# Kernel tuning notes

Hardware: AMD Instinct MI355X
Metric: run time of the kernel (lower is better)

Reference implementation:

```python
import math
import jax, jax.numpy as jnp
from jax import lax
import numpy as np

D_MODEL = 1024
BATCH = 8
SEQ = 2048
DEPTH = 2

CHUNK = 64
Q_BLOCK = 128
EPS = 1e-6

MLA_HEADS = 8
MLA_NOPE = 64
MLA_ROPE = 32
MLA_V = 64
MLA_Q_RANK = 256
MLA_KV_RANK = 128
MLA_WIDTH = MLA_HEADS * MLA_V
MLA_QK_DIM = MLA_NOPE + MLA_ROPE
ROPE_THETA = 10000.0

FOX_HEADS = 8
FOX_HEAD_DIM = 64
FOX_WIDTH = FOX_HEADS * FOX_HEAD_DIM

S5_WIDTH = 512
S5_GROUP = 16
S5_GROUPS = S5_WIDTH // S5_GROUP
S5_STATE = 64
DT_MIN = 1e-3
DT_MAX = 1e-1

BRANCH_WIDTH = MLA_WIDTH + FOX_WIDTH + S5_WIDTH
IN_SPLITS = (MLA_Q_RANK, MLA_KV_RANK, MLA_ROPE,
             FOX_WIDTH, FOX_WIDTH, FOX_WIDTH, FOX_HEADS,
             S5_WIDTH,
             MLA_WIDTH, FOX_WIDTH, S5_WIDTH,
             D_MODEL, D_MODEL, D_MODEL)
IN_WIDTH = MLA_Q_RANK + MLA_KV_RANK + MLA_ROPE + 3 * FOX_WIDTH + FOX_HEADS + S5_WIDTH + BRANCH_WIDTH + 3 * D_MODEL


def rmsnorm(x, g):
    xf = x.astype(jnp.float32)
    y = xf * lax.rsqrt(jnp.mean(xf * xf, axis=-1, keepdims=True) + EPS)
    return (y * g.astype(jnp.float32)).astype(x.dtype)


def rope_tables(positions, dtype):
    inv = 1.0 / (ROPE_THETA ** (jnp.arange(0, MLA_ROPE, 2, dtype=jnp.float32) / MLA_ROPE))
    ang = positions.astype(jnp.float32)[..., None] * inv
    return jnp.cos(ang).astype(dtype)[:, :, None, :], jnp.sin(ang).astype(dtype)[:, :, None, :]


def apply_rope(x, cos, sin):
    x1, x2 = jnp.split(x, 2, axis=-1)
    return jnp.concatenate([x1 * cos - x2 * sin, x1 * sin + x2 * cos], axis=-1)


def swept_attention(q, k, v, scale, chunk_causal, cum_logf=None):
    S = q.shape[1]
    outs = []
    for i in range(S // Q_BLOCK):
        q0, q1 = i * Q_BLOCK, (i + 1) * Q_BLOCK
        kv_end = q1
        logits = jnp.einsum('bqhd,bkhd->bhqk', q[:, q0:q1], k[:, :kv_end]).astype(jnp.float32) * scale
        qpos = jnp.arange(q0, q1)[:, None]
        kpos = jnp.arange(kv_end)[None, :]
        if chunk_causal:
            allowed = (kpos // CHUNK) <= (qpos // CHUNK)
        else:
            allowed = kpos <= qpos
        if cum_logf is not None:
            c_q = jnp.transpose(cum_logf[:, q0:q1], (0, 2, 1))[..., :, None]
            c_k = jnp.transpose(cum_logf[:, :kv_end], (0, 2, 1))[..., None, :]
            logits = logits + (c_q - c_k)
        logits = jnp.where(allowed, logits, -jnp.inf)
        p = jax.nn.softmax(logits, axis=-1).astype(v.dtype)
        outs.append(jnp.einsum('bhqk,bkhd->bqhd', p, v[:, :kv_end]))
    return jnp.concatenate(outs, axis=1)


def mla_branch(cq, ckv, kpe, cos, sin, q_a_norm, w_q_up, kv_a_norm, w_kv_up, q_norm, k_norm):
    Bsz, S, _ = cq.shape
    q = (rmsnorm(cq, q_a_norm) @ w_q_up).reshape(Bsz, S, MLA_HEADS, MLA_QK_DIM)
    q_nope, q_pe = jnp.split(q, [MLA_NOPE], axis=-1)
    kv = (rmsnorm(ckv, kv_a_norm) @ w_kv_up).reshape(Bsz, S, MLA_HEADS, MLA_NOPE + MLA_V)
    k_nope, v = jnp.split(kv, [MLA_NOPE], axis=-1)
    k_pe = apply_rope(kpe[:, :, None, :], cos, sin)
    q = jnp.concatenate([q_nope, apply_rope(q_pe, cos, sin)], axis=-1)
    k = jnp.concatenate([k_nope, jnp.broadcast_to(k_pe, (Bsz, S, MLA_HEADS, MLA_ROPE))], axis=-1)
    q = rmsnorm(q, q_norm)
    k = rmsnorm(k, k_norm)
    y = swept_attention(q, k, v, 1.0 / math.sqrt(MLA_QK_DIM), chunk_causal=True)
    return y.reshape(Bsz, S, MLA_WIDTH)


def fox_branch(fq, fk, fv, ff, b_f, q_norm, k_norm):
    Bsz, S, _ = fq.shape
    q = rmsnorm(fq.reshape(Bsz, S, FOX_HEADS, FOX_HEAD_DIM), q_norm)
    k = rmsnorm(fk.reshape(Bsz, S, FOX_HEADS, FOX_HEAD_DIM), k_norm)
    v = fv.reshape(Bsz, S, FOX_HEADS, FOX_HEAD_DIM)
    log_f = jax.nn.log_sigmoid(ff.astype(jnp.float32) + b_f.astype(jnp.float32))
    cum = jnp.cumsum(log_f, axis=1)
    y = swept_attention(q, k, v, 1.0 / math.sqrt(FOX_HEAD_DIM), chunk_causal=False, cum_logf=cum)
    return y.reshape(Bsz, S, FOX_WIDTH)


def _ssm_combine(e1, e2):
    a1r, a1i, b1r, b1i = e1
    a2r, a2i, b2r, b2i = e2
    return (a2r * a1r - a2i * a1i,
            a2r * a1i + a2i * a1r,
            a2r * b1r - a2i * b1i + b2r,
            a2r * b1i + a2i * b1r + b2i)


def s5_branch(u, lam_re, lam_im, log_dt, b_re, b_im, c_re, c_im, d_skip, w_glu, b_glu):
    Bsz, S, _ = u.shape
    uf = u.astype(jnp.float32).reshape(Bsz, S, S5_GROUPS, S5_GROUP)
    dt = jnp.exp(log_dt.astype(jnp.float32))[:, None]
    lr = lam_re.astype(jnp.float32)
    li = lam_im.astype(jnp.float32)
    mag = jnp.exp(lr * dt)
    a_re = mag * jnp.cos(li * dt)
    a_im = mag * jnp.sin(li * dt)
    den = lr * lr + li * li
    f_re = ((a_re - 1.0) * lr + a_im * li) / den
    f_im = (a_im * lr - (a_re - 1.0) * li) / den
    br = b_re.astype(jnp.float32)
    bi = b_im.astype(jnp.float32)
    bb_re = f_re[..., None] * br - f_im[..., None] * bi
    bb_im = f_re[..., None] * bi + f_im[..., None] * br
    bu_re = jnp.einsum('bsgc,gnc->bsgn', uf, bb_re)
    bu_im = jnp.einsum('bsgc,gnc->bsgn', uf, bb_im)
    a_re_full = jnp.broadcast_to(a_re, bu_re.shape)
    a_im_full = jnp.broadcast_to(a_im, bu_re.shape)
    _, _, x_re, x_im = lax.associative_scan(_ssm_combine, (a_re_full, a_im_full, bu_re, bu_im), axis=1)
    y = (jnp.einsum('bsgn,gcn->bsgc', x_re, c_re.astype(jnp.float32))
         - jnp.einsum('bsgn,gcn->bsgc', x_im, c_im.astype(jnp.float32)))
    y = (y + d_skip.astype(jnp.float32).reshape(S5_GROUPS, S5_GROUP) * uf).reshape(Bsz, S, S5_WIDTH)
    z = jax.nn.gelu(y)
    z = z * jax.nn.sigmoid(z @ w_glu.astype(jnp.float32) + b_glu.astype(jnp.float32))
    return z.astype(u.dtype)


def hybrid_layer(x, cos, sin, norm_g, w_in,
                 mla_q_a_norm, mla_w_q_up, mla_kv_a_norm, mla_w_kv_up, mla_q_norm, mla_k_norm,
                 fox_b_f, fox_q_norm, fox_k_norm,
                 s5_lambda_re, s5_lambda_im, s5_log_dt, s5_b_re, s5_b_im, s5_c_re, s5_c_im,
                 s5_d, s5_w_glu, s5_b_glu, w_branch_out, w_out):
    h = rmsnorm(x, norm_g)
    proj = h @ w_in
    offsets = np.cumsum(IN_SPLITS)[:-1].tolist()
    (cq, ckv, kpe, fq, fk, fv, ff, s5u,
     g_mla, g_fox, g_s5, m_mla, m_fox, m_s5) = jnp.split(proj, offsets, axis=-1)

    y_mla = mla_branch(cq, ckv, kpe, cos, sin, mla_q_a_norm, mla_w_q_up,
                       mla_kv_a_norm, mla_w_kv_up, mla_q_norm, mla_k_norm)
    y_fox = fox_branch(fq, fk, fv, ff, fox_b_f, fox_q_norm, fox_k_norm)
    y_s5 = s5_branch(s5u, s5_lambda_re, s5_lambda_im, s5_log_dt, s5_b_re, s5_b_im,
                     s5_c_re, s5_c_im, s5_d, s5_w_glu, s5_b_glu)

    wo_mla, wo_fox, wo_s5 = jnp.split(w_branch_out, [MLA_WIDTH, MLA_WIDTH + FOX_WIDTH], axis=0)
    o_mla = (y_mla * jax.nn.silu(g_mla)) @ wo_mla
    o_fox = (y_fox * jax.nn.silu(g_fox)) @ wo_fox
    o_s5 = (y_s5 * jax.nn.silu(g_s5)) @ wo_s5
    merged = jax.nn.sigmoid(m_mla) * o_mla + jax.nn.sigmoid(m_fox) * o_fox + jax.nn.sigmoid(m_s5) * o_s5
    return x + merged @ w_out


def setup_inputs(seed: int = 0) -> dict:
    key = jax.random.key(seed)
    ks = jax.random.split(key, 32)
    f32 = jnp.float32

    def nrm(k, shape, scale):
        return jax.random.normal(k, shape, f32) * scale

    def gain(k, shape):
        return 1.0 + 0.02 * jax.random.normal(k, shape, f32)

    L = DEPTH
    x = jax.random.normal(ks[0], (BATCH, SEQ, D_MODEL), f32)
    start = jax.random.randint(ks[1], (BATCH, 1), 0, 4096, dtype=jnp.int32)
    positions = start + jnp.arange(SEQ, dtype=jnp.int32)[None, :]
    n_idx = jnp.arange(S5_STATE, dtype=f32)
    log_dt = jax.random.uniform(ks[17], (L, S5_GROUPS), f32, math.log(DT_MIN), math.log(DT_MAX))
    return {
        "x": x,
        "positions": positions,
        "norm_g": gain(ks[2], (L, D_MODEL)),
        "w_in": nrm(ks[3], (L, D_MODEL, IN_WIDTH), D_MODEL ** -0.5),
        "mla_q_a_norm": gain(ks[4], (L, MLA_Q_RANK)),
        "mla_w_q_up": nrm(ks[5], (L, MLA_Q_RANK, MLA_HEADS * MLA_QK_DIM), MLA_Q_RANK ** -0.5),
        "mla_kv_a_norm": gain(ks[6], (L, MLA_KV_RANK)),
        "mla_w_kv_up": nrm(ks[7], (L, MLA_KV_RANK, MLA_HEADS * (MLA_NOPE + MLA_V)), MLA_KV_RANK ** -0.5),
        "mla_q_norm": gain(ks[8], (L, MLA_QK_DIM)),
        "mla_k_norm": gain(ks[9], (L, MLA_QK_DIM)),
        "fox_b_f": 1.0 + 0.5 * jax.random.normal(ks[10], (L, FOX_HEADS), f32),
        "fox_q_norm": gain(ks[11], (L, FOX_HEAD_DIM)),
        "fox_k_norm": gain(ks[12], (L, FOX_HEAD_DIM)),
        "s5_lambda_re": -0.5 * (1.0 + 0.02 * jax.random.normal(ks[13], (L, S5_GROUPS, S5_STATE), f32)),
        "s5_lambda_im": math.pi * n_idx + 0.01 * jax.random.normal(ks[14], (L, S5_GROUPS, S5_STATE), f32),
        "s5_log_dt": log_dt,
        "s5_b_re": nrm(ks[15], (L, S5_GROUPS, S5_STATE, S5_GROUP), (2.0 * S5_GROUP) ** -0.5),
        "s5_b_im": nrm(ks[16], (L, S5_GROUPS, S5_STATE, S5_GROUP), (2.0 * S5_GROUP) ** -0.5),
        "s5_c_re": nrm(ks[18], (L, S5_GROUPS, S5_GROUP, S5_STATE), (2.0 * S5_STATE) ** -0.5),
        "s5_c_im": nrm(ks[19], (L, S5_GROUPS, S5_GROUP, S5_STATE), (2.0 * S5_STATE) ** -0.5),
        "s5_d": nrm(ks[20], (L, S5_WIDTH), 1.0),
        "s5_w_glu": nrm(ks[21], (L, S5_WIDTH, S5_WIDTH), S5_WIDTH ** -0.5),
        "s5_b_glu": nrm(ks[22], (L, S5_WIDTH), 0.02),
        "w_branch_out": nrm(ks[23], (L, BRANCH_WIDTH, D_MODEL), MLA_WIDTH ** -0.5),
        "w_out": nrm(ks[24], (L, D_MODEL, D_MODEL), D_MODEL ** -0.5),
    }


def reference(x, positions, norm_g, w_in,
              mla_q_a_norm, mla_w_q_up, mla_kv_a_norm, mla_w_kv_up, mla_q_norm, mla_k_norm,
              fox_b_f, fox_q_norm, fox_k_norm,
              s5_lambda_re, s5_lambda_im, s5_log_dt, s5_b_re, s5_b_im, s5_c_re, s5_c_im,
              s5_d, s5_w_glu, s5_b_glu, w_branch_out, w_out):
    cos, sin = rope_tables(positions, x.dtype)
    h = x
    for l in range(DEPTH):
        h = hybrid_layer(h, cos, sin, norm_g[l], w_in[l],
                         mla_q_a_norm[l], mla_w_q_up[l], mla_kv_a_norm[l], mla_w_kv_up[l],
                         mla_q_norm[l], mla_k_norm[l],
                         fox_b_f[l], fox_q_norm[l], fox_k_norm[l],
                         s5_lambda_re[l], s5_lambda_im[l], s5_log_dt[l], s5_b_re[l], s5_b_im[l],
                         s5_c_re[l], s5_c_im[l], s5_d[l], s5_w_glu[l], s5_b_glu[l],
                         w_branch_out[l], w_out[l])
    return h
```

## Files before the change

### kernel.hip

```cpp
#include <hip/hip_runtime.h>
#include <hip/hip_cooperative_groups.h>
#include <cstdint>
#include <cstdio>
namespace cg = cooperative_groups;

#ifndef MK_LAUNCHES
#define MK_LAUNCHES 1
#endif
#ifndef USE_XCD_BAR
#define USE_XCD_BAR 1
#endif

#define LAS __attribute__((address_space(3)))
typedef unsigned short bf16_t;
typedef short bf16x8 __attribute__((ext_vector_type(8)));
typedef short s16x4 __attribute__((ext_vector_type(4)));
typedef float f32x2 __attribute__((ext_vector_type(2)));
typedef float f32x4 __attribute__((ext_vector_type(4)));
typedef float f32x16 __attribute__((ext_vector_type(16)));
typedef unsigned u32x2 __attribute__((ext_vector_type(2)));
typedef unsigned u32x4 __attribute__((ext_vector_type(4)));

constexpr int T_ = 16384, S_ = 2048, NB_ = 8, DM = 1024, NL = 2;
constexpr int NPROJ = 2560;
constexpr int NIN = 7168;
constexpr int IN_SRC = 7080;
constexpr float EPS = 1e-6f;
constexpr float LOG2E = 1.4426950408889634f;
constexpr int NPH = 1 + 7 * NL;

constexpr size_t KiB = 1024, MiB = 1024 * 1024;
constexpr size_t WS_CTL = 0;
constexpr size_t WS_SS = 64 * KiB;
constexpr size_t WS_FF32 = 256 * KiB;
constexpr size_t WS_CUM = 768 * KiB;
constexpr size_t WS_TA = 1280 * KiB;
constexpr size_t WS_TBB = 1344 * KiB;
constexpr size_t WS_TC = 1856 * KiB;
constexpr size_t WS_SSQ = 2432 * KiB;
constexpr size_t WS_SSKV = 2560 * KiB;
constexpr size_t WS_E = 3 * MiB;
constexpr size_t WS_WQ = 7 * MiB;
constexpr size_t WS_WKV = WS_WQ + 768 * KiB;
constexpr size_t WS_WGLU = WS_WKV + 1 * MiB;
constexpr size_t WS_WBO = WS_WGLU + 1 * MiB;
constexpr size_t WS_WOUT = WS_WBO + 6 * MiB;
constexpr size_t WS_WIN = 20 * MiB;
constexpr size_t WS_XG = 48 * MiB;
constexpr size_t WS_PROJ = 80 * MiB;
constexpr size_t WS_QUP = 160 * MiB;
constexpr size_t WS_KVUP = 184 * MiB;
constexpr size_t WS_KM = 216 * MiB;
constexpr size_t WS_Z = 240 * MiB;
constexpr size_t WS_END = 256 * MiB;
static_assert(WS_WOUT + 4 * MiB <= WS_WIN && WS_WIN + 28 * MiB <= WS_XG, "ws map");

__device__ __forceinline__ unsigned pk_bf16(float lo, float hi) {
    typedef __bf16 b2 __attribute__((ext_vector_type(2)));
    f32x2 v = {lo, hi}; b2 b = __builtin_convertvector(v, b2); return __builtin_bit_cast(unsigned, b);
}
__device__ __forceinline__ float bf_lo(unsigned w) { return __uint_as_float(w << 16); }
__device__ __forceinline__ float bf_hi(unsigned w) { return __uint_as_float(w & 0xffff0000u); }
__device__ __forceinline__ float bf2f(bf16_t h) { return __uint_as_float(((unsigned)h) << 16); }
// ... 175 lines not shown
            for (int m = 0; m < 4; ++m) { const int row = row0 + ai * 128 + m * 16; const float r_ = rsqrtf(rs[ai][m] * (1.f / DM) + EPS); bf16_t* rp = P + (size_t)row * NPROJ + col0;
#pragma unroll
                for (int bj = 0; bj < 2; ++bj) { const f32x4 v0 = acc[ai][bj][m][0] * r_, v1 = acc[ai][bj][m][1] * r_;
                    u32x4 w; w.x = pk_bf16(v0[0], v0[1]); w.y = pk_bf16(v0[2], v0[3]); w.z = pk_bf16(v1[0], v1[1]); w.w = pk_bf16(v1[2], v1[3]);
                    *(u32x4*)(rp + bj * 128) = w;
                    if (u.pn == 1 && bj == 1 && wc == 1 && fq == 0) { float* f = ff32 + (size_t)row * 8; *(f32x4*)f = v0; *(f32x4*)(f + 4) = v1; } }
                if (u.pn < 2) {
                    const f32x4 a0 = acc[ai][0][m][0] * r_, a1 = acc[ai][0][m][1] * r_; float sq = (a0[0] * a0[0] + a0[1] * a0[1]) + (a0[2] * a0[2] + a0[3] * a0[3]) + (a1[0] * a1[0] + a1[1] * a1[1]) + (a1[2] * a1[2] + a1[3] * a1[3]);
                    if (u.pn == 0) { const f32x4 b0 = acc[ai][1][m][0] * r_, b1 = acc[ai][1][m][1] * r_; sq += (b0[0] * b0[0] + b0[1] * b0[1]) + (b0[2] * b0[2] + b0[3] * b0[3]) + (b1[0] * b1[0] + b1[1] * b1[1]) + (b1[2] * b1[2] + b1[3] * b1[3]); }
                    sq += __shfl_xor(sq, 16); sq += __shfl_xor(sq, 32);
                    if (fq == 0) atomicAdd(ssq + (u.pn == 0 ? 0 : NL * T_) + row, sq); } }
        return false;
    }
};

struct SchedUp { const char* P; const char* WQ; const char* WKV; int G, c;
    __device__ __forceinline__ bool next(int i, Unit& u) const {
        long L = (long)i * G + c; int pm, pn;
        if (G == 256) { if (c < 128 || i >= 4) return false; L = (long)i * 128 + (c - 128); }
        if (L < 256) { tile_at(L, 64, 4, pm, pn); u.A = P + (size_t)pm * 256 * NPROJ * 2 + 256 * 2; u.B = WKV + (size_t)pn * 256 * 256 * 2; u.kind = 1; }
        else { if (!tile_at(L - 256, 64, 3, pm, pn)) return false; u.A = P + (size_t)pm * 256 * NPROJ * 2; u.B = WQ + (size_t)pn * 256 * 256 * 2; u.kind = 0; }
        u.pm = pm; u.pn = pn; return true; }
};
struct SchedPlain { const char* A; size_t a_tile_bytes; const char* B; size_t b_tile_bytes; int nN, G, c;
    __device__ __forceinline__ bool next(int i, Unit& u) const {
        int pm, pn; if (!tile_at((long)i * G + c, 64, nN, pm, pn)) return false;
        u.A = A + (size_t)pm * a_tile_bytes; u.B = B + (size_t)pn * b_tile_bytes; u.pm = pm; u.pn = pn; u.kind = 0; return true; }
};
struct EpiUp { static constexpr bool PERM = true; bf16_t* QUP; bf16_t* KM; bf16_t* VM; const float* ssq;
    __device__ __forceinline__ bool operator()(f32x4 (&acc)[2][2][4][2], const Unit& u, int wr, int wc, int fr, int fq) const {
        const int row0 = u.pm * 256 + wr * 64 + fr, col0 = u.pn * 256 + wc * 32 + 8 * fq;
        float rs[2][4];
#pragma unroll
        for (int ai = 0; ai < 2; ++ai)
#pragma unroll
            for (int m = 0; m < 4; ++m) rs[ai][m] = ssq[(u.kind ? NL * T_ : 0) + row0 + ai * 128 + m * 16];
        const float inv = u.kind ? (1.f / 128) : (1.f / 256);
        bf16_t* dbase[2]; int dstr[2];
#pragma unroll
        for (int bj = 0; bj < 2; ++bj) { const int col = col0 + bj * 128;
            if (u.kind == 0) { dbase[bj] = QUP + col; dstr[bj] = 768; }
            else { const int hd = col >> 7, d = col & 127; if (d < 64) { dbase[bj] = KM + 96 * hd + d; dstr[bj] = 768; } else { dbase[bj] = VM + 64 * hd + (d - 64); dstr[bj] = 512; } } }
#pragma unroll
        for (int ai = 0; ai < 2; ++ai)
#pragma unroll
            for (int m = 0; m < 4; ++m) { const int row = row0 + ai * 128 + m * 16; const float r_ = rsqrtf(rs[ai][m] * inv + EPS);
#pragma unroll
                for (int bj = 0; bj < 2; ++bj) { const f32x4 v0 = acc[ai][bj][m][0] * r_, v1 = acc[ai][bj][m][1] * r_;
                    u32x4 w; w.x = pk_bf16(v0[0], v0[1]); w.y = pk_bf16(v0[2], v0[3]); w.z = pk_bf16(v1[0], v1[1]); w.w = pk_bf16(v1[2], v1[3]);
                    *(u32x4*)(dbase[bj] + (size_t)row * dstr[bj]) = w; } }
// ... 31 lines not shown
#pragma unroll
            for (int bj = 0; bj < 2; ++bj) { bv[bj][0] = *(const f32x4*)(bias + c0 + bj * 128); bv[bj][1] = *(const f32x4*)(bias + c0 + bj * 128 + 4); }
#pragma unroll
            for (int ai = 0; ai < 2; ++ai) {
                u32x4 yv[4][2];
#pragma unroll
                for (int m = 0; m < 4; ++m)
#pragma unroll
                    for (int bj = 0; bj < 2; ++bj) yv[m][bj] = *(const u32x4*)(Z + (size_t)(row0 + ai * 128 + m * 16) * 512 + c0 + bj * 128);
#pragma unroll
                for (int m = 0; m < 4; ++m) { const int row = row0 + ai * 128 + m * 16;
#pragma unroll
                    for (int bj = 0; bj < 2; ++bj) { const int c = c0 + bj * 128; const f32x4 v0 = acc[ai][bj][m][0] + bv[bj][0], v1 = acc[ai][bj][m][1] + bv[bj][1];
                        const u32x4 z = yv[m][bj];
                        u32x4 w;
                        w.x = pk_bf16(bf_lo(z.x) * sigmoidf_(v0[0]), bf_hi(z.x) * sigmoidf_(v0[1]));
                        w.y = pk_bf16(bf_lo(z.y) * sigmoidf_(v0[2]), bf_hi(z.y) * sigmoidf_(v0[3]));
                        w.z = pk_bf16(bf_lo(z.z) * sigmoidf_(v1[0]), bf_hi(z.z) * sigmoidf_(v1[1]));
                        w.w = pk_bf16(bf_lo(z.w) * sigmoidf_(v1[2]), bf_hi(z.w) * sigmoidf_(v1[3]));
                        *(u32x4*)(P + (size_t)row * NPROJ + c) = w; } }
            }
            return false;
        }
        float rs[2][4];
#pragma unroll
        for (int ai = 0; ai < 2; ++ai)
#pragma unroll
            for (int m = 0; m < 4; ++m) rs[ai][m] = ss[row0 + ai * 128 + m * 16];
#pragma unroll
        for (int ai = 0; ai < 2; ++ai) {
            u32x4 yv[4][2];
#pragma unroll
            for (int m = 0; m < 4; ++m) { const int row = row0 + ai * 128 + m * 16;
#pragma unroll
                for (int bj = 0; bj < 2; ++bj) { const int c = c0 + bj * 128;
                    const bf16_t* ysrc = (br == 0) ? (QUP + (size_t)row * 768 + 96 * (c >> 6) + (c & 63)) : (br == 1) ? (P + (size_t)row * NPROJ + 512 + c) : (P + (size_t)row * NPROJ + c);
                    yv[m][bj] = *(const u32x4*)ysrc; } }
#pragma unroll
            for (int m = 0; m < 4; ++m) { const int row = row0 + ai * 128 + m * 16; const float r_ = rsqrtf(rs[ai][m] * (1.f / DM) + EPS);
#pragma unroll
                for (int bj = 0; bj < 2; ++bj) { const int c = c0 + bj * 128;
                    const u32x4 y = yv[m][bj];
                    const f32x4 v0 = acc[ai][bj][m][0] * r_, v1 = acc[ai][bj][m][1] * r_;
                    u32x4 w;
                    w.x = pk_bf16(bf_lo(y.x) * siluf_(v0[0]), bf_hi(y.x) * siluf_(v0[1]));
                    w.y = pk_bf16(bf_lo(y.y) * siluf_(v0[2]), bf_hi(y.y) * siluf_(v0[3]));
                    w.z = pk_bf16(bf_lo(y.z) * siluf_(v1[0]), bf_hi(y.z) * siluf_(v1[1]));
                    w.w = pk_bf16(bf_lo(y.w) * siluf_(v1[2]), bf_hi(y.w) * siluf_(v1[3]));
                    *(u32x4*)(ABO + ((size_t)br * T_ + row) * 512 + c) = w; } }
        }
        return false;
    }
};
enum { MOP_KEEP = 0, MOP_STORE_O = 1, MOP_GATE_RMW = 2, MOP_STORE_S = 3, MOP_O_RMW = 4, MOP_FIRST = 8 };
struct SchedMerge { const char* ws; int l, G, c;
    __device__ __forceinline__ bool next(int i, Unit& u) const {
        const char* ABO = ws + WS_KVUP; const char* WBO = ws + WS_WBO + (size_t)l * 3 * 1024 * 512 * 2; const char* XG = ws + WS_XG; const char* WIN = ws + WS_WIN + (size_t)l * 2 * NIN * 512 * 2;
        int pm, pn; if (!tile_at((long)(i / 9) * G + c, 64, 4, pm, pn)) return false;
        const int j = i % 9; int typ, br, h = 0, op;
        if (G != 256 || !(c & 1)) { br = j / 3; const int s_ = j % 3; typ = s_ != 0; h = s_ - 1; op = s_ == 0 ? MOP_STORE_O : s_ == 1 ? MOP_KEEP : (MOP_GATE_RMW | (br == 0 ? MOP_FIRST : 0)); }
        else if (j < 2) { typ = 1; br = 2; h = j; op = j ? MOP_STORE_S : MOP_KEEP; }
        else { const int jj = j - 2, g = jj / 3, r = jj % 3; br = g;
            if (g == 2) { typ = 0; op = MOP_O_RMW; }
            else if (r == 0) { typ = 0; op = MOP_STORE_O; }
            else { typ = 1; h = r - 1; op = r == 1 ? MOP_KEEP : (MOP_GATE_RMW | (g == 0 ? MOP_FIRST : 0)); } }
        if (typ == 0) { u.A = ABO + ((size_t)br * T_ + (size_t)pm * 256) * 512 * 2; u.B = WBO + ((size_t)br * 1024 + (size_t)pn * 256) * 512 * 2; }
        else { u.A = XG + ((size_t)h * T_ + (size_t)pm * 256) * 512 * 2; u.B = WIN + ((size_t)h * NIN + 4096 + (size_t)br * 1024 + (size_t)pn * 256) * 512 * 2; }
        u.pm = pm; u.pn = pn; u.kind = op; return true;
    }
};
struct EpiMerge { static constexpr bool PERM = true; unsigned char* ws; int l, slot;
    __device__ __forceinline__ bool operator()(f32x4 (&acc)[2][2][4][2], const Unit& u, int wr, int wc, int fr, int fq) const {
        const int op = u.kind & 7; const bool first = (u.kind & MOP_FIRST) != 0;
        if (op == MOP_KEEP) return true;
        bf16_t* OSCR = (bf16_t*)(ws + WS_PROJ); bf16_t* MERGED = OSCR + (size_t)T_ * 1024; bf16_t* SCR2 = (bf16_t*)(ws + WS_Z) + (size_t)slot * 65536; const float* ss = (const float*)(ws + WS_SS) + (size_t)l * T_;
        const int rt0 = wr * 64 + fr, ct0 = wc * 32 + 8 * fq;
        const int row0 = u.pm * 256 + rt0, col0 = u.pn * 256 + ct0;
        if (op == MOP_STORE_O) {
#pragma unroll
            for (int ai = 0; ai < 2; ++ai)
#pragma unroll
                for (int m = 0; m < 4; ++m) { const size_t off = (size_t)(row0 + ai * 128 + m * 16) * 1024 + col0;
#pragma unroll
                    for (int bj = 0; bj < 2; ++bj) { const f32x4 v0 = acc[ai][bj][m][0], v1 = acc[ai][bj][m][1];
                        u32x4 w; w.x = pk_bf16(v0[0], v0[1]); w.y = pk_bf16(v0[2], v0[3]); w.z = pk_bf16(v1[0], v1[1]); w.w = pk_bf16(v1[2], v1[3]);
                        *(u32x4*)(OSCR + off + bj * 128) = w; } }
            return false;
        }
        if (op == MOP_O_RMW) {
#pragma unroll
            for (int qd = 0; qd < 4; ++qd) { const int ai = qd >> 1, m0 = (qd & 1) * 2;
                u32x4 sv[2][2], pv[2][2];
#pragma unroll
                for (int mm = 0; mm < 2; ++mm) { const int rr = ai * 128 + (m0 + mm) * 16; const size_t off = (size_t)(row0 + rr) * 1024 + col0;
#pragma unroll
                    for (int bj = 0; bj < 2; ++bj) { sv[mm][bj] = *(const u32x4*)(SCR2 + (size_t)(rt0 + rr) * 256 + ct0 + bj * 128); pv[mm][bj] = *(const u32x4*)(MERGED + off + bj * 128); } }
#pragma unroll
                for (int mm = 0; mm < 2; ++mm) { const int m = m0 + mm; const size_t off = (size_t)(row0 + ai * 128 + m * 16) * 1024 + col0;
#pragma unroll
                    for (int bj = 0; bj < 2; ++bj) { const f32x4 v0 = acc[ai][bj][m][0], v1 = acc[ai][bj][m][1]; const u32x4 g = sv[mm][bj], p = pv[mm][bj];
                        u32x4 w;
                        w.x = pk_bf16(bf_lo(p.x) + bf_lo(g.x) * v0[0], bf_hi(p.x) + bf_hi(g.x) * v0[1]); w.y = pk_bf16(bf_lo(p.y) + bf_lo(g.y) * v0[2], bf_hi(p.y) + bf_hi(g.y) * v0[3]);
                        w.z = pk_bf16(bf_lo(p.z) + bf_lo(g.z) * v1[0], bf_hi(p.z) + bf_hi(g.z) * v1[1]); w.w = pk_bf16(bf_lo(p.w) + bf_lo(g.w) * v1[2], bf_hi(p.w) + bf_hi(g.w) * v1[3]);
                        *(u32x4*)(MERGED + off + bj * 128) = w; } }
            }
            return false;
        }
        if (op == MOP_STORE_S) {
            float rs[2][4];
#pragma unroll
            for (int ai = 0; ai < 2; ++ai)
#pragma unroll
                for (int m = 0; m < 4; ++m) rs[ai][m] = ss[row0 + ai * 128 + m * 16];
#pragma unroll
            for (int ai = 0; ai < 2; ++ai)
#pragma unroll
                for (int m = 0; m < 4; ++m) { const int rr = ai * 128 + m * 16; const float r_ = rsqrtf(rs[ai][m] * (1.f / DM) + EPS);
#pragma unroll
                    for (int bj = 0; bj < 2; ++bj) { const f32x4 v0 = acc[ai][bj][m][0] * r_, v1 = acc[ai][bj][m][1] * r_;
                        u32x4 w; w.x = pk_bf16(sigmoidf_(v0[0]), sigmoidf_(v0[1])); w.y = pk_bf16(sigmoidf_(v0[2]), sigmoidf_(v0[3])); w.z = pk_bf16(sigmoidf_(v1[0]), sigmoidf_(v1[1])); w.w = pk_bf16(sigmoidf_(v1[2]), sigmoidf_(v1[3]));
                        *(u32x4*)(SCR2 + (size_t)(rt0 + rr) * 256 + ct0 + bj * 128) = w; } }
            return false;
        }
#pragma unroll
        for (int ai = 0; ai < 2; ++ai)
#pragma unroll
            for (int m = 0; m < 4; ++m) { const size_t off = (size_t)(row0 + ai * 128 + m * 16) * 1024 + col0;
                u32x4 ov[2], pv[2]; const float rq_ = ss[row0 + ai * 128 + m * 16];
#pragma unroll
                for (int bj = 0; bj < 2; ++bj) { ov[bj] = *(const u32x4*)(OSCR + off + bj * 128); pv[bj] = (u32x4){0u, 0u, 0u, 0u}; if (!first) pv[bj] = *(const u32x4*)(MERGED + off + bj * 128); }
                const float r_ = rsqrtf(rq_ * (1.f / DM) + EPS);
// ... 314 lines not shown
    if (part == 0) { const float* x = ap->in[I_X]; const float* g0 = ap->in[I_NORMG]; bf16_t* XG = (bf16_t*)(ws + WS_XG); float* ss = (float*)(ws + WS_SS);
      f32x4 gv[4];
#pragma unroll
      for (int j = 0; j < 4; ++j) gv[j] = *(const f32x4*)(g0 + j * 256 + lane * 4);
      f32x4 nxv[4];
      const int gwv = c.vb * 8 + wave; const bool g256 = grid_g() == 256; const int row_b = g256 ? gwv * 8 : gw, row_s = g256 ? 1 : ngw, row_e = g256 ? gwv * 8 + 8 : T_;
#pragma unroll
      for (int j = 0; j < 4; ++j) nxv[j] = *(const f32x4*)(x + (size_t)(row_b < T_ ? row_b : 0) * DM + j * 256 + lane * 4);
      for (int row = row_b; row < row_e; row += row_s) { float s = 0.f; f32x4 v[4];
#pragma unroll
          for (int j = 0; j < 4; ++j) v[j] = nxv[j];
          { const int nrow = (row + row_s < row_e) ? row + row_s : row;
#pragma unroll
            for (int j = 0; j < 4; ++j) nxv[j] = *(const f32x4*)(x + (size_t)nrow * DM + j * 256 + lane * 4); }
          SBAR();
#pragma unroll
          for (int j = 0; j < 4; ++j) { const int col = j * 256 + lane * 4; const f32x4 g = gv[j];
              s += (v[j][0] * v[j][0] + v[j][1] * v[j][1]) + (v[j][2] * v[j][2] + v[j][3] * v[j][3]);
              u32x2 w; w.x = pk_bf16(v[j][0] * g[0], v[j][1] * g[1]); w.y = pk_bf16(v[j][2] * g[2], v[j][3] * g[3]);
              *(u32x2*)(XG + ((size_t)(col >> 9) * T_ + row) * 512 + (col & 511)) = w; }
          s = wave_sum(s); if (lane == 0) ss[row] = s; }
      for (long i = gtid; i < T_; i += gthreads) ss[T_ + i] = 0.f;
      for (long i = gtid; i < 2 * NL * T_; i += gthreads) ((float*)(ws + WS_SSQ))[i] = 0.f;
      for (long i = gtid; i < (long)NL * 1024 * 16; i += gthreads) *(u32x4*)((bf16_t*)(ws + WS_WKV) + (i >> 4) * 256 + 128 + (i & 15) * 8) = (u32x4){0u, 0u, 0u, 0u}; }
}

struct S5Coef { float a1r, a1i, a2r, a2i, a3r, a3i, a4r, a4i; };
__device__ __forceinline__ S5Coef s5_coef(float ar, float ai) { S5Coef q; q.a1r = ar; q.a1i = ai; q.a2r = ar * ar - ai * ai; q.a2i = 2.f * ar * ai; q.a3r = q.a2r * ar - q.a2i * ai; q.a3i = q.a2r * ai + q.a2i * ar; q.a4r = q.a2r * q.a2r - q.a2i * q.a2i; q.a4i = 2.f * q.a2r * q.a2i; return q; }
__device__ __forceinline__ float other_half(float v, int hi) { auto rr = __builtin_amdgcn_permlane32_swap(__float_as_uint(v), __float_as_uint(v), false, false); return __uint_as_float(hi ? rr[0] : rr[1]); }
template <bool NEEDX>
__device__ __forceinline__ void s5_scan32(f32x16& xr, f32x16& xi, const S5Coef& q, float& sr, float& si, int hi) {
    float er[4], ei[4];
#pragma unroll
    for (int k = 0; k < 4; ++k) {
        const float r0 = xr[4 * k], i0 = xi[4 * k];
        const float r1 = q.a1r * r0 - q.a1i * i0 + xr[4 * k + 1], i1 = q.a1r * i0 + q.a1i * r0 + xi[4 * k + 1];
        const float r2 = q.a1r * r1 - q.a1i * i1 + xr[4 * k + 2], i2 = q.a1r * i1 + q.a1i * r1 + xi[4 * k + 2];
        const float r3 = q.a1r * r2 - q.a1i * i2 + xr[4 * k + 3], i3 = q.a1r * i2 + q.a1i * r2 + xi[4 * k + 3];
        if (NEEDX) { xr[4 * k + 1] = r1; xi[4 * k + 1] = i1; xr[4 * k + 2] = r2; xi[4 * k + 2] = i2; xr[4 * k + 3] = r3; xi[4 * k + 3] = i3; }
        er[k] = r3; ei[k] = i3;
    }
    float pr[4], pi[4];
#pragma unroll
    for (int k = 0; k < 4; ++k) {
        const float orr = other_half(er[k], hi), oii = other_half(ei[k], hi);
        const float e0r = hi ? orr : er[k], e0i = hi ? oii : ei[k], e1r = hi ? er[k] : orr, e1i = hi ? ei[k] : oii;
// ... 227 lines not shown
#pragma unroll 1
        for (int e = 0; e < 2; ++e)
            attn::attn_unit<96, false>(QUP + r0 * 768 + 96 * h, 768, KM + r0 * 768 + 96 * h, 768, KVUP + r0 * 512 + 64 * h, 512, nullptr, (e ? p : 7 - p) * 256, c.ldsg, dry, 0.f, 0);
#pragma unroll 1
        for (int e = 0; e < 2; ++e)
            attn::attn_unit<64, true>(P + r0 * NPROJ + 512 + 64 * h, NPROJ, P + r0 * NPROJ + 1024 + 64 * h, NPROJ, P + r0 * NPROJ + 1536 + 64 * h, NPROJ, cum, (2 * p + e) * 256, c.ldsg, dry, sbound, e ? T0f[1] : T0f[0]);
    }
}

#if USE_XCD_BAR
#define XB_TMO      128
#define XB_XCNT(j)  (256  + 64 * (j))
#define XB_XSUB(j)  (1280 + 64 * (j))
#define XB_XGEN(j)  (2304 + 64 * (j))
#define XB_TOP      3328
#define XB_TOPGEN   3392
#define XCD_BAR_WORDS 3456
#define XB_SPIN_CAP (1u << 22)
__device__ __forceinline__ unsigned xb_ld(unsigned* p)              { return __hip_atomic_load(p, __ATOMIC_RELAXED, __HIP_MEMORY_SCOPE_AGENT); }
__device__ __forceinline__ unsigned xb_add(unsigned* p, unsigned v) { return __hip_atomic_fetch_add(p, v, __ATOMIC_RELAXED, __HIP_MEMORY_SCOPE_AGENT); }
__device__ __forceinline__ unsigned xb_xcc_id() { return (unsigned)__builtin_amdgcn_s_getreg((3 << 11) | 20) & 0xFu; }
#define XB_SPIN(cond, bar) do { unsigned _sp = 0; while (cond) { __builtin_amdgcn_s_sleep(1); \
    if ((++_sp & 255u) == 0u) { if (xb_ld(&(bar)[XB_TMO])) break; if (_sp > XB_SPIN_CAP) { atomicAdd(&(bar)[XB_TMO], 1u); break; } } } } while (0)
struct XcdBarrier { unsigned* bar; unsigned x; volatile LAS unsigned* st; };
__device__ __forceinline__ XcdBarrier xcd_barrier_post(unsigned* bar, volatile LAS unsigned* st) {
    XcdBarrier b; b.bar = bar; b.x = xb_xcc_id(); b.st = st;
    if (threadIdx.x == 0) (void)xb_add(&bar[XB_XCNT(b.x)], 1u);
    return b;
}
__device__ __forceinline__ void xcd_barrier_complete(unsigned* bar, unsigned x, unsigned& nloc, unsigned& nx) {
    const unsigned G = gridDim.x * gridDim.y * gridDim.z;
    unsigned sum, cnt, mine, sp = 0u;
    for (;;) {
        sum = 0u; cnt = 0u; mine = 0u;
#pragma unroll
        for (unsigned j = 0; j < 16; ++j) { const unsigned c = xb_ld(&bar[XB_XCNT(j)]); sum += c; cnt += (c > 0u) ? 1u : 0u; mine = (j == x) ? c : mine; }
        if (sum == G) break;
        __builtin_amdgcn_s_sleep(1);
        if ((++sp & 255u) == 0u) { if (xb_ld(&bar[XB_TMO])) break; if (sp > XB_SPIN_CAP) { atomicAdd(&bar[XB_TMO], 1u); break; } }
    }
    nloc = mine > 0u ? mine : 1u; nx = cnt > 0u ? cnt : 1u;
}
__device__ __forceinline__ void xcd_barrier(const XcdBarrier& b) {
    asm volatile("s_waitcnt vmcnt(0)" ::: "memory");
    __syncthreads();
    if (threadIdx.x == 0) {
        unsigned* bar = b.bar;
        __builtin_amdgcn_s_waitcnt(0);
        unsigned nloc = b.st[0], nx = b.st[1];
        if (nloc == 0u) { xcd_barrier_complete(bar, b.x, nloc, nx); b.st[0] = nloc; b.st[1] = nx; }
        const unsigned old = xb_add(&bar[XB_XSUB(b.x)], 1u);
        const unsigned gen = old / nloc;
        if (old + 1u == (gen + 1u) * nloc) {
            __builtin_amdgcn_fence(__ATOMIC_RELEASE, "agent");
            asm volatile("s_waitcnt vmcnt(0)" ::: "memory");
            const unsigned og = xb_add(&bar[XB_TOP], 1u);
            const unsigned tg = og / nx;
            if (og + 1u == (tg + 1u) * nx) xb_add(&bar[XB_TOPGEN], 1u);
            else XB_SPIN(xb_ld(&bar[XB_TOPGEN]) == tg, bar);
            __builtin_amdgcn_fence(__ATOMIC_ACQUIRE, "agent");
            xb_add(&bar[XB_XGEN(b.x)], 1u);
            asm volatile("s_waitcnt vmcnt(0)" ::: "memory");
        } else {
            XB_SPIN(xb_ld(&bar[XB_XGEN(b.x)]) == gen, bar);
            __builtin_amdgcn_fence(__ATOMIC_ACQUIRE, "agent");
            asm volatile("s_waitcnt vmcnt(0)" ::: "memory");
        }
    }
    __syncthreads();
}
#endif

constexpr int LDS_MAIN = 131072, LDS_BYTES = LDS_MAIN + 1024;
// ... 5 lines not shown
    EpiProj E{(bf16_t*)(ws + WS_PROJ), (const float*)(ws + WS_SS) + (size_t)l * T_, (float*)(ws + WS_FF32), (float*)(ws + WS_SSQ) + (size_t)l * T_};
    pg8::gemm_phase(c.lds, 512, 512, 8, S, E);
}
__device__ __forceinline__ void ph_fv(const Ctx& c, int l) {
    ArgsP ap = get_args(); unsigned char* ws = ap->ws;
    SchedIn S{(const char*)(ws + WS_XG), (const char*)(ws + WS_WIN) + (size_t)l * 2 * NIN * 512 * 2, 1, grid_g(), c.bid};
    EpiProj E{(bf16_t*)(ws + WS_PROJ), (const float*)(ws + WS_SS) + (size_t)l * T_, (float*)(ws + WS_FF32), (float*)(ws + WS_SSQ) + (size_t)l * T_};
    pg8::gemm_phase(c.lds, 512, 512, 8, S, E);
}
__device__ __forceinline__ void ph_up(const Ctx& c, int l) {
    ArgsP ap = get_args(); unsigned char* ws = ap->ws;
    SchedUp S{(const char*)(ws + WS_PROJ), (const char*)(ws + WS_WQ) + (size_t)l * 768 * 256 * 2, (const char*)(ws + WS_WKV) + (size_t)l * 1024 * 256 * 2, grid_g(), c.bid};
    EpiUp E{(bf16_t*)(ws + WS_QUP), (bf16_t*)(ws + WS_KM), (bf16_t*)(ws + WS_KVUP), (const float*)(ws + WS_SSQ) + (size_t)l * T_}; pg8::gemm_phase(c.lds, NPROJ, 256, 4, S, E);
}
__device__ __forceinline__ void ph_gate(const Ctx& c, int l) {
    ArgsP ap = get_args(); unsigned char* ws = ap->ws;
    SchedGate S{(const char*)ws, l, grid_g(), c.bid};
    EpiGate E{ws, ap->in[I_BGLU] + l * 512, l};
    pg8::gemm_phase(c.lds, 512, 512, 8, S, E);
}
__device__ __forceinline__ void ph_merge(const Ctx& c, int l) {
    ArgsP ap = get_args(); unsigned char* ws = ap->ws;
    SchedMerge S{(const char*)ws, l, grid_g(), c.bid};
    EpiMerge E{ws, l, c.bid >> 1};
    pg8::gemm_phase(c.lds, 512, 512, 8, S, E);
}
__device__ __forceinline__ void ph_out(const Ctx& c, int l, bool dry) {
    ArgsP ap = get_args(); unsigned char* ws = ap->ws;
    SchedPlain S{(const char*)(ws + WS_PROJ) + (size_t)T_ * 1024 * 2, (size_t)256 * 1024 * 2, (const char*)(ws + WS_WOUT) + (size_t)l * DM * DM * 2, (size_t)256 * 1024 * 2, 4, grid_g(), c.bid};
    const bool lastl = (l == NL - 1);
    EpiOut E{l == 0 ? ap->in[I_X] : (const float*)ap->out, ap->out, lastl ? nullptr : (bf16_t*)(ws + WS_XG), lastl ? nullptr : ap->in[I_NORMG] + (l + 1) * DM, lastl ? nullptr : (float*)(ws + WS_SS) + (size_t)(l + 1) * T_, dry};
    pg8::gemm_phase(c.lds, 1024, 1024, 16, S, E);
}

__global__ void __launch_bounds__(512, 2) trunk_fwd(Args args) {
    extern __shared__ __attribute__((aligned(16))) unsigned char lds[];
    Ctx c; c.lds = (LAS unsigned char*)lds; c.ldsg = (char*)lds; c.G = gridDim.x; c.bid = blockIdx.x; c.vb = (gridDim.x == 256) ? (int)((blockIdx.x & 7) * 32 + (blockIdx.x >> 3)) : (int)blockIdx.x;
#if MK_LAUNCHES == 1
#if USE_XCD_BAR
    if (threadIdx.x < 4) ((volatile LAS unsigned*)(c.lds + LDS_MAIN))[threadIdx.x] = 0u;
    __syncthreads();
    XcdBarrier bar = xcd_barrier_post((unsigned*)(args.ws + WS_CTL) + 4096, (volatile LAS unsigned*)(c.lds + LDS_MAIN));
#define GRID_BAR() xcd_barrier(bar)
#else
    cg::grid_group grid = cg::this_grid();
#define GRID_BAR() grid.sync()
#endif
#else
#define GRID_BAR() do {} while (0)
#endif
    const int lo = args.ph_lo, hi = args.ph_hi;
#ifndef PH_MASK
#define PH_MASK 0xfff
#endif
#define IN(k) (lo <= (k) && (k) < hi)
#define PHM(j) ((PH_MASK >> (j)) & 1)
#define SEAM(k) do { if (IN(k) && IN((k) + 1)) GRID_BAR(); } while (0)

#ifndef ENABLE_PROBES
#define ENABLE_PROBES 0
#endif
#if ENABLE_PROBES
    const int probe = args.probe;
#define REP(j) for (int rep = (probe == (j)) ? 0 : 1; rep < 2; ++rep)
#else
#define REP(j) for (int rep = 1; rep < 2; ++rep)
#endif
    if (PHM(0) && IN(0)) { REP(1) phase0(c, 0); } SEAM(0);
    for (int l = 0; l < NL; ++l) {
        const int pb = 1 + 7 * l;
        if (PHM(1) && IN(pb + 0)) {
            if (l == 0 && (c.bid & 1)) { phase0(c, 1); __syncthreads(); }
            REP(2) ph_inproj(c, l);
            if (l == 0 && !(c.bid & 1)) phase0(c, 1); }
        SEAM(pb + 0);
        if (IN(pb + 1)) {
            if (c.bid & 1) { if (PHM(9)) REP(5) s5_pass<false>(c, l, false); if (PHM(2)) REP(4) ph_fv(c, l); if (PHM(2)) REP(3) ph_up(c, l); }
            else { if (PHM(2)) REP(4) ph_fv(c, l); if (PHM(2)) REP(3) ph_up(c, l); if (PHM(9)) REP(5) s5_pass<false>(c, l, false); } }
        SEAM(pb + 1);
        if (IN(pb + 2)) {
            if (c.bid & 1) { if (PHM(10)) REP(7) s5_pass<true>(c, l, rep == 0); if (PHM(3)) REP(6) prep_phase(c, l, rep == 0); }
            else { if (PHM(3)) REP(6) prep_phase(c, l, rep == 0); if (PHM(10)) REP(7) s5_pass<true>(c, l, rep == 0); } }
        SEAM(pb + 2);
        if (IN(pb + 3)) { if (PHM(4)) REP(8) attn_phase(c, l, rep == 0); }
        SEAM(pb + 3);
        if (PHM(5) && IN(pb + 4)) REP(10) ph_gate(c, l);
        SEAM(pb + 4);
        if (PHM(6) && IN(pb + 5)) REP(11) ph_merge(c, l);
        SEAM(pb + 5);
        if (PHM(7) && IN(pb + 6)) REP(12) ph_out(c, l, rep == 0);
        SEAM(pb + 6);
    }
#undef IN
#undef SEAM
}

extern "C" void kernel_launch(void* const* d_in, const int* in_sizes, int n_in, void* d_out, int out_size, void* d_ws, size_t ws_size, hipStream_t stream) {
    static int grid = 0;
    if (grid == 0) {
        if (n_in != 25 || in_sizes[0] != T_ * DM || out_size != T_ * DM || ws_size < WS_END) {
            fprintf(stderr, "kernel_launch: shape mismatch n_in %d in0 %d out %d ws %zu (need %zu)\n", n_in, n_in > 0 ? in_sizes[0] : -1, out_size, ws_size, (size_t)WS_END); grid = -1; return; }
        int dev = 0, cus = 0, per_cu = 0;
        hipGetDevice(&dev); hipDeviceGetAttribute(&cus, hipDeviceAttributeMultiprocessorCount, dev);
        if (hipFuncSetAttribute((const void*)trunk_fwd, hipFuncAttributeMaxDynamicSharedMemorySize, LDS_BYTES) != hipSuccess) { fprintf(stderr, "kernel_launch: hipFuncSetAttribute failed\n"); grid = -1; return; }
        if (hipOccupancyMaxActiveBlocksPerMultiprocessor(&per_cu, (const void*)trunk_fwd, 512, LDS_BYTES) != hipSuccess || per_cu < 1) { fprintf(stderr, "kernel_launch: occupancy query says %d\n", per_cu); per_cu = 1; }
        (void)hipGetLastError();
        grid = cus;
    }
    if (grid < 0) return;
    hipMemsetAsync((char*)d_ws + WS_CTL, 0, 64 * KiB, stream);
    Args a{};
    for (int i = 0; i < 25; ++i) a.in[i] = (const float*)d_in[i];
    a.out = (float*)d_out; a.ws = (unsigned char*)d_ws;
#ifdef PROBE_PHASE
// ... 19 lines not shown
```

Before: 1.253 ms.

## Replace grid-wide barriers with per-XCD batch-local barriers between phases

Most inter-phase grid barriers now become barriers over only the 32 blocks of each XCD, with each XCD handling one batch (pm>>3 selects batch-local scratch). Scratch layouts for S5 branch outputs, merge output and SCR2 are remapped per batch so each XCD's data stays disjoint. The goal is to cut the cost of device-wide synchronization and let XCDs run ahead independently, at the price of assuming the tile schedule maps each batch to one XCD. A wrong schedule mapping would cause races.

Measured after the change: 1.225 ms. -2.3%, faster.

```diff
diff --git a/kernel.hip b/kernel.hip
--- a/kernel.hip
+++ b/kernel.hip
@@ -39,6 +39,7 @@
 constexpr size_t WS_TC = 1856 * KiB;
 constexpr size_t WS_SSQ = 2432 * KiB;
 constexpr size_t WS_SSKV = 2560 * KiB;
+constexpr size_t WS_PBAR = 2688 * KiB;
 constexpr size_t WS_E = 3 * MiB;
 constexpr size_t WS_WQ = 7 * MiB;
 constexpr size_t WS_WKV = WS_WQ + 768 * KiB;
@@ -260,10 +261,10 @@
         else { if (!tile_at(L - 256, 64, 3, pm, pn)) return false; u.A = P + (size_t)pm * 256 * NPROJ * 2; u.B = WQ + (size_t)pn * 256 * 256 * 2; u.kind = 0; }
         u.pm = pm; u.pn = pn; return true; }
 };
-struct SchedPlain { const char* A; size_t a_tile_bytes; const char* B; size_t b_tile_bytes; int nN, G, c;
+struct SchedPlain { const char* A; size_t a_tile_bytes, a_batch_bytes; const char* B; size_t b_tile_bytes; int nN, G, c;
     __device__ __forceinline__ bool next(int i, Unit& u) const {
         int pm, pn; if (!tile_at((long)i * G + c, 64, nN, pm, pn)) return false;
-        u.A = A + (size_t)pm * a_tile_bytes; u.B = B + (size_t)pn * b_tile_bytes; u.pm = pm; u.pn = pn; u.kind = 0; return true; }
+        u.A = A + (size_t)(pm >> 3) * a_batch_bytes + (size_t)(pm & 7) * a_tile_bytes; u.B = B + (size_t)pn * b_tile_bytes; u.pm = pm; u.pn = pn; u.kind = 0; return true; }
 };
 struct EpiUp { static constexpr bool PERM = true; bf16_t* QUP; bf16_t* KM; bf16_t* VM; const float* ssq;
     __device__ __forceinline__ bool operator()(f32x4 (&acc)[2][2][4][2], const Unit& u, int wr, int wc, int fr, int fq) const {
@@ -341,6 +342,7 @@
             }
             return false;
         }
+        const unsigned abo2 = (br == 2) ? (unsigned)(u.pm >> 3) * (512u << 10) : 0u;
         float rs[2][4];
 #pragma unroll
         for (int ai = 0; ai < 2; ++ai)
@@ -366,7 +368,7 @@
                     w.y = pk_bf16(bf_lo(y.y) * siluf_(v0[2]), bf_hi(y.y) * siluf_(v0[3]));
                     w.z = pk_bf16(bf_lo(y.z) * siluf_(v1[0]), bf_hi(y.z) * siluf_(v1[1]));
                     w.w = pk_bf16(bf_lo(y.w) * siluf_(v1[2]), bf_hi(y.w) * siluf_(v1[3]));
-                    *(u32x4*)(ABO + ((size_t)br * T_ + row) * 512 + c) = w; } }
+                    *(u32x4*)(ABO + ((size_t)br * T_ + row) * 512 + abo2 + c) = w; } }
         }
         return false;
     }
@@ -383,16 +385,18 @@
             if (g == 2) { typ = 0; op = MOP_O_RMW; }
             else if (r == 0) { typ = 0; op = MOP_STORE_O; }
             else { typ = 1; h = r - 1; op = r == 1 ? MOP_KEEP : (MOP_GATE_RMW | (g == 0 ? MOP_FIRST : 0)); } }
-        if (typ == 0) { u.A = ABO + ((size_t)br * T_ + (size_t)pm * 256) * 512 * 2; u.B = WBO + ((size_t)br * 1024 + (size_t)pn * 256) * 512 * 2; }
+        if (typ == 0) { u.A = ABO + ((size_t)br * T_ + (size_t)pm * 256) * 512 * 2 + (br == 2 ? (size_t)(pm >> 3) << 20 : 0); u.B = WBO + ((size_t)br * 1024 + (size_t)pn * 256) * 512 * 2; }
         else { u.A = XG + ((size_t)h * T_ + (size_t)pm * 256) * 512 * 2; u.B = WIN + ((size_t)h * NIN + 4096 + (size_t)br * 1024 + (size_t)pn * 256) * 512 * 2; }
         u.pm = pm; u.pn = pn; u.kind = op; return true;
     }
 };
-struct EpiMerge { static constexpr bool PERM = true; unsigned char* ws; int l, slot;
+struct EpiMerge { static constexpr bool PERM = true; unsigned char* ws; int l, bid;
+    __device__ __forceinline__ bf16_t* scr2() const { unsigned b_ = (unsigned)bid; asm volatile("" : "+s"(b_)); const unsigned sb = b_ & 7u, sk = (b_ >> 3) & 31u;
+        return (bf16_t*)(ws + (sk < 16u ? (unsigned)WS_Z + sb * (2u << 20) + sk * 131072u : (unsigned)WS_PROJ + sb * (10u << 20) + (8u << 20) + (sk - 16u) * 131072u)); }
     __device__ __forceinline__ bool operator()(f32x4 (&acc)[2][2][4][2], const Unit& u, int wr, int wc, int fr, int fq) const {
         const int op = u.kind & 7; const bool first = (u.kind & MOP_FIRST) != 0;
         if (op == MOP_KEEP) return true;
-        bf16_t* OSCR = (bf16_t*)(ws + WS_PROJ); bf16_t* MERGED = OSCR + (size_t)T_ * 1024; bf16_t* SCR2 = (bf16_t*)(ws + WS_Z) + (size_t)slot * 65536; const float* ss = (const float*)(ws + WS_SS) + (size_t)l * T_;
+        bf16_t* OSCR = (bf16_t*)(ws + WS_PROJ) + (unsigned)(u.pm >> 3) * (3u << 20); bf16_t* MERGED = OSCR + (size_t)S_ * 1024; const float* ss = (const float*)(ws + WS_SS) + (size_t)l * T_;
         const int rt0 = wr * 64 + fr, ct0 = wc * 32 + 8 * fq;
         const int row0 = u.pm * 256 + rt0, col0 = u.pn * 256 + ct0;
         if (op == MOP_STORE_O) {
@@ -407,6 +411,7 @@
             return false;
         }
         if (op == MOP_O_RMW) {
+            bf16_t* SCR2 = scr2();
 #pragma unroll
             for (int qd = 0; qd < 4; ++qd) { const int ai = qd >> 1, m0 = (qd & 1) * 2;
                 u32x4 sv[2][2], pv[2][2];
@@ -426,6 +431,7 @@
             return false;
         }
         if (op == MOP_STORE_S) {
+            bf16_t* SCR2 = scr2();
             float rs[2][4];
 #pragma unroll
             for (int ai = 0; ai < 2; ++ai)
@@ -786,6 +792,7 @@
           s = wave_sum(s); if (lane == 0) ss[row] = s; }
       for (long i = gtid; i < T_; i += gthreads) ss[T_ + i] = 0.f;
       for (long i = gtid; i < 2 * NL * T_; i += gthreads) ((float*)(ws + WS_SSQ))[i] = 0.f;
+      for (long i = gtid; i < 8 * 3456; i += gthreads) ((unsigned*)(ws + WS_PBAR))[i] = 0u;
       for (long i = gtid; i < (long)NL * 1024 * 16; i += gthreads) *(u32x4*)((bf16_t*)(ws + WS_WKV) + (i >> 4) * 256 + 128 + (i & 15) * 8) = (u32x4){0u, 0u, 0u, 0u}; }
 }
 
@@ -1059,14 +1066,13 @@
 __device__ __forceinline__ unsigned xb_xcc_id() { return (unsigned)__builtin_amdgcn_s_getreg((3 << 11) | 20) & 0xFu; }
 #define XB_SPIN(cond, bar) do { unsigned _sp = 0; while (cond) { __builtin_amdgcn_s_sleep(1); \
     if ((++_sp & 255u) == 0u) { if (xb_ld(&(bar)[XB_TMO])) break; if (_sp > XB_SPIN_CAP) { atomicAdd(&(bar)[XB_TMO], 1u); break; } } } } while (0)
-struct XcdBarrier { unsigned* bar; unsigned x; volatile LAS unsigned* st; };
-__device__ __forceinline__ XcdBarrier xcd_barrier_post(unsigned* bar, volatile LAS unsigned* st) {
-    XcdBarrier b; b.bar = bar; b.x = xb_xcc_id(); b.st = st;
+struct XcdBarrier { unsigned* bar; unsigned x; volatile LAS unsigned* st; unsigned nexp; };
+__device__ __forceinline__ XcdBarrier xcd_barrier_post(unsigned* bar, volatile LAS unsigned* st, unsigned nexp) {
+    XcdBarrier b; b.bar = bar; b.x = xb_xcc_id(); b.st = st; b.nexp = nexp;
     if (threadIdx.x == 0) (void)xb_add(&bar[XB_XCNT(b.x)], 1u);
     return b;
 }
-__device__ __forceinline__ void xcd_barrier_complete(unsigned* bar, unsigned x, unsigned& nloc, unsigned& nx) {
-    const unsigned G = gridDim.x * gridDim.y * gridDim.z;
+__device__ __forceinline__ void xcd_barrier_complete(unsigned* bar, unsigned x, unsigned G, unsigned& nloc, unsigned& nx) {
     unsigned sum, cnt, mine, sp = 0u;
     for (;;) {
         sum = 0u; cnt = 0u; mine = 0u;
@@ -1085,7 +1091,7 @@
         unsigned* bar = b.bar;
         __builtin_amdgcn_s_waitcnt(0);
         unsigned nloc = b.st[0], nx = b.st[1];
-        if (nloc == 0u) { xcd_barrier_complete(bar, b.x, nloc, nx); b.st[0] = nloc; b.st[1] = nx; }
+        if (nloc == 0u) { xcd_barrier_complete(bar, b.x, b.nexp, nloc, nx); b.st[0] = nloc; b.st[1] = nx; }
         const unsigned old = xb_add(&bar[XB_XSUB(b.x)], 1u);
         const unsigned gen = old / nloc;
         if (old + 1u == (gen + 1u) * nloc) {
@@ -1137,12 +1143,12 @@
 __device__ __forceinline__ void ph_merge(const Ctx& c, int l) {
     ArgsP ap = get_args(); unsigned char* ws = ap->ws;
     SchedMerge S{(const char*)ws, l, grid_g(), c.bid};
-    EpiMerge E{ws, l, c.bid >> 1};
+    EpiMerge E{ws, l, c.bid};
     pg8::gemm_phase(c.lds, 512, 512, 8, S, E);
 }
 __device__ __forceinline__ void ph_out(const Ctx& c, int l, bool dry) {
     ArgsP ap = get_args(); unsigned char* ws = ap->ws;
-    SchedPlain S{(const char*)(ws + WS_PROJ) + (size_t)T_ * 1024 * 2, (size_t)256 * 1024 * 2, (const char*)(ws + WS_WOUT) + (size_t)l * DM * DM * 2, (size_t)256 * 1024 * 2, 4, grid_g(), c.bid};
+    SchedPlain S{(const char*)(ws + WS_PROJ) + (size_t)S_ * 1024 * 2, (size_t)256 * 1024 * 2, (size_t)10 << 20, (const char*)(ws + WS_WOUT) + (size_t)l * DM * DM * 2, (size_t)256 * 1024 * 2, 4, grid_g(), c.bid};
     const bool lastl = (l == NL - 1);
     EpiOut E{l == 0 ? ap->in[I_X] : (const float*)ap->out, ap->out, lastl ? nullptr : (bf16_t*)(ws + WS_XG), lastl ? nullptr : ap->in[I_NORMG] + (l + 1) * DM, lastl ? nullptr : (float*)(ws + WS_SS) + (size_t)(l + 1) * T_, dry};
     pg8::gemm_phase(c.lds, 1024, 1024, 16, S, E);
@@ -1155,8 +1161,11 @@
 #if USE_XCD_BAR
     if (threadIdx.x < 4) ((volatile LAS unsigned*)(c.lds + LDS_MAIN))[threadIdx.x] = 0u;
     __syncthreads();
-    XcdBarrier bar = xcd_barrier_post((unsigned*)(args.ws + WS_CTL) + 4096, (volatile LAS unsigned*)(c.lds + LDS_MAIN));
+    XcdBarrier bar = xcd_barrier_post((unsigned*)(args.ws + WS_CTL) + 4096, (volatile LAS unsigned*)(c.lds + LDS_MAIN), gridDim.x);
+    XcdBarrier pbar = bar;
 #define GRID_BAR() xcd_barrier(bar)
+#define PIPE_BAR() xcd_barrier(pbar)
+#define HAVE_PIPE_BAR 1
 #else
     cg::grid_group grid = cg::this_grid();
 #define GRID_BAR() grid.sync()
@@ -1171,6 +1180,11 @@
 #define IN(k) (lo <= (k) && (k) < hi)
 #define PHM(j) ((PH_MASK >> (j)) & 1)
 #define SEAM(k) do { if (IN(k) && IN((k) + 1)) GRID_BAR(); } while (0)
+#ifdef HAVE_PIPE_BAR
+#define SEAMP(k) do { if (IN(k) && IN((k) + 1)) PIPE_BAR(); } while (0)
+#else
+#define SEAMP(k) SEAM(k)
+#endif
 
 #ifndef ENABLE_PROBES
 #define ENABLE_PROBES 0
@@ -1182,29 +1196,33 @@
 #define REP(j) for (int rep = 1; rep < 2; ++rep)
 #endif
     if (PHM(0) && IN(0)) { REP(1) phase0(c, 0); } SEAM(0);
+#ifdef HAVE_PIPE_BAR
+    if (gridDim.x == 256 && lo == 0 && hi == NPH)
+        pbar = xcd_barrier_post((unsigned*)(args.ws + WS_PBAR) + (blockIdx.x & 7) * XCD_BAR_WORDS, (volatile LAS unsigned*)(c.lds + LDS_MAIN) + 2, 32u);
+#endif
     for (int l = 0; l < NL; ++l) {
         const int pb = 1 + 7 * l;
         if (PHM(1) && IN(pb + 0)) {
             if (l == 0 && (c.bid & 1)) { phase0(c, 1); __syncthreads(); }
             REP(2) ph_inproj(c, l);
             if (l == 0 && !(c.bid & 1)) phase0(c, 1); }
-        SEAM(pb + 0);
+        if (l == 0) SEAM(pb + 0); else SEAMP(pb + 0);
         if (IN(pb + 1)) {
             if (c.bid & 1) { if (PHM(9)) REP(5) s5_pass<false>(c, l, false); if (PHM(2)) REP(4) ph_fv(c, l); if (PHM(2)) REP(3) ph_up(c, l); }
             else { if (PHM(2)) REP(4) ph_fv(c, l); if (PHM(2)) REP(3) ph_up(c, l); if (PHM(9)) REP(5) s5_pass<false>(c, l, false); } }
-        SEAM(pb + 1);
+        SEAMP(pb + 1);
         if (IN(pb + 2)) {
             if (c.bid & 1) { if (PHM(10)) REP(7) s5_pass<true>(c, l, rep == 0); if (PHM(3)) REP(6) prep_phase(c, l, rep == 0); }
             else { if (PHM(3)) REP(6) prep_phase(c, l, rep == 0); if (PHM(10)) REP(7) s5_pass<true>(c, l, rep == 0); } }
-        SEAM(pb + 2);
+        SEAMP(pb + 2);
         if (IN(pb + 3)) { if (PHM(4)) REP(8) attn_phase(c, l, rep == 0); }
-        SEAM(pb + 3);
+        SEAMP(pb + 3);
         if (PHM(5) && IN(pb + 4)) REP(10) ph_gate(c, l);
-        SEAM(pb + 4);
+        SEAMP(pb + 4);
         if (PHM(6) && IN(pb + 5)) REP(11) ph_merge(c, l);
-        SEAM(pb + 5);
+        SEAMP(pb + 5);
         if (PHM(7) && IN(pb + 6)) REP(12) ph_out(c, l, rep == 0);
-        SEAM(pb + 6);
+        SEAMP(pb + 6);
     }
 #undef IN
 #undef SEAM
```
